# Kernel tuning notes

Measured on AMD Instinct MI355X. Metric: run time of the kernel, lower is better.

The kernel has to match this reference:

```python
import jax
import jax.numpy as jnp
from jax import lax
import numpy as np

D_MODEL = 2048
BATCH = 4
SEQ = 4096
DEPTH = 2

GRID_W = 64
CTX_LEN = 256
MIX_WIDTH = D_MODEL

RET_WIDTH = D_MODEL // 4
RET_HEAD_DIM = 128
RET_HEADS = RET_WIDTH // RET_HEAD_DIM
RET_CHUNK = 128
RET_GN_EPS = 1e-5

MLA_WIDTH = D_MODEL // 2
MLA_V = 128
MLA_HEADS = MLA_WIDTH // MLA_V
MLA_NOPE = 128
MLA_ROPE = 64
Q_LORA = D_MODEL // 4
KV_LORA = D_MODEL // 8
ATTN_BLOCK = 128
ROPE_BASE = 10000.0
MLA_SCALE = (MLA_NOPE + MLA_ROPE) ** -0.5

RWKV_WIDTH = D_MODEL // 4
RWKV_HEAD = 64
RWKV_HEADS = RWKV_WIDTH // RWKV_HEAD
RWKV_LORA = 64
RWKV_FEAT = 3 * RWKV_WIDTH + 4 * RWKV_LORA
RWKV_GN_EPS = 64e-5

IN_WIDTHS = (RET_WIDTH, RET_WIDTH, RET_WIDTH, RET_WIDTH,
             Q_LORA, KV_LORA, MLA_ROPE, MLA_WIDTH,
             RWKV_FEAT, RWKV_WIDTH)
N_IN = sum(IN_WIDTHS)

ALPHA = (2 * DEPTH) ** 0.25
OUT_INIT = (8 * DEPTH) ** -0.25
LN_EPS = 1e-5
RMS_EPS = 1e-6
F32 = jnp.float32


def split_cols(p, widths):
    out, start = [], 0
    for w in widths:
        out.append(p[..., start:start + w])
        start += w
    return out


def layer_norm(x, g, b, eps=LN_EPS):
    xf = x.astype(F32)
    mu = jnp.mean(xf, -1, keepdims=True)
    var = jnp.mean(jnp.square(xf - mu), -1, keepdims=True)
    return ((xf - mu) * lax.rsqrt(var + eps)).astype(x.dtype) * g + b


def rms_norm(x, g, eps=RMS_EPS):
    xf = x.astype(F32)
    return (xf * lax.rsqrt(jnp.mean(jnp.square(xf), -1, keepdims=True) + eps)).astype(x.dtype) * g


def head_group_norm(y, g, n_heads, eps):
    shp = y.shape
    yh = y.reshape(shp[:-1] + (n_heads, shp[-1] // n_heads)).astype(F32)
    mu = jnp.mean(yh, -1, keepdims=True)
    var = jnp.mean(jnp.square(yh - mu), -1, keepdims=True)
    return ((yh - mu) * lax.rsqrt(var + eps)).reshape(shp).astype(y.dtype) * g


def axial_rope(x, row, col):
    nf = MLA_ROPE // 4
    inv = ROPE_BASE ** (-jnp.arange(nf, dtype=F32) / nf)
    extra = (1,) * (x.ndim - 3)

    def rot(xh, pos):
        ang = pos.astype(F32)[:, None] * inv[None, :]
        ang = ang.reshape((ang.shape[0],) + extra + (nf,))
        cos, sin = jnp.cos(ang).astype(x.dtype), jnp.sin(ang).astype(x.dtype)
        x1, x2 = xh[..., :nf], xh[..., nf:]
        return jnp.concatenate([x1 * cos - x2 * sin, x2 * cos + x1 * sin], -1)

    half = MLA_ROPE // 2
    return jnp.concatenate([rot(x[..., :half], row), rot(x[..., half:], col)], -1)


def bidir_concat(a_ctx, a_lat):
    fwd = jnp.concatenate([a_ctx, a_lat], axis=1)
    bwd = jnp.concatenate([jnp.flip(a_ctx, 1), jnp.flip(a_lat, 1)], axis=1)
    return jnp.stack([fwd, bwd], 0)


def bidir_merge(y, n_ctx):
    y_ctx = y[0, :, :n_ctx] + jnp.flip(y[1, :, :n_ctx], 1)
    y_lat = y[0, :, n_ctx:] + jnp.flip(y[1, :, n_ctx:], 1)
    return y_ctx, y_lat


def centred_shift(p, mu):
    prev = jnp.pad(p[:, :-1], ((0, 0), (1, 0), (0, 0)))
    nxt = jnp.pad(p[:, 1:], ((0, 0), (0, 1), (0, 0)))
    return p + mu[0] * (prev - p) + mu[1] * (nxt - p)


def retention_bidir(q, k, v, decay_logit):
    out_dtype = q.dtype
    q, k, v = (t.astype(F32) for t in (q, k, v))
    n_dir, bsz, length, n_h, dh = q.shape
    C = RET_CHUNK
    nc = length // C
    k = k * dh ** -0.5
    q, k, v = (t.reshape(n_dir, bsz, nc, C, n_h, dh) for t in (q, k, v))
    log_g = jax.nn.log_sigmoid(decay_logit.astype(F32))
    i = jnp.arange(C, dtype=F32)
    rel = i[:, None] - i[None, :]
    dmask = jnp.where(rel >= 0, jnp.exp(jnp.maximum(rel, 0.0)[None, None] * log_g[:, :, None, None]), 0.0)
    s = jnp.einsum('dbnihe,dbnjhe->dbnhij', q, k) * dmask[:, None, None]
    intra = jnp.einsum('dbnhij,dbnjhe->dbnihe', s, v)
    zeta = jnp.exp((C - 1 - i)[None, :] * log_g[:, :, None])
    xi = jnp.exp((i + 1)[None, :] * log_g[:, :, None])
    u = jnp.einsum('dbnjhk,dhj,dbnjhv->ndbhkv', k, zeta, v)
    g_chunk = jnp.exp(C * log_g)[:, None, :, None, None]

    def step(state, u_n):
        return state * g_chunk + u_n, state

    _, s_prev = lax.scan(step, jnp.zeros(u.shape[1:], F32), u)
    cross = jnp.einsum('dbnihk,dhi,ndbhkv->dbnihv', q, xi, s_prev)
    return (intra + cross).reshape(n_dir, bsz, length, n_h * dh).astype(out_dtype)


def mla_attend(q_nope, q_rope, k_nope, k_rope, v):
    s = jnp.einsum('bqhd,bkhd->bhqk', q_nope, k_nope) + jnp.einsum('bqhr,bkr->bhqk', q_rope, k_rope)
    p = jax.nn.softmax(s.astype(F32) * MLA_SCALE, axis=-1).astype(v.dtype)
    return jnp.einsum('bhqk,bkhd->bqhd', p, v)


def rwkv7_bidir(r, k, v, w_lora, a_lora, w0, w2, a0, a2, k_k, k_a):
    out_dtype = r.dtype
    r, k, v, w_lora, a_lora = (t.astype(F32) for t in (r, k, v, w_lora, a_lora))
    n_dir, bsz, length, width = r.shape
    w_in_d = jnp.stack([w_lora[0, ..., :RWKV_LORA], w_lora[1, ..., RWKV_LORA:]])
    a_in_d = jnp.stack([a_lora[0, ..., :RWKV_LORA], a_lora[1, ..., RWKV_LORA:]])
    w_log = -jax.nn.softplus(-(w0[:, None, None] + jnp.einsum('dblr,drc->dblc', jnp.tanh(w_in_d), w2))) - 0.5
    decay = jnp.exp(-jnp.exp(w_log))
    a_rate = jax.nn.sigmoid(a0[:, None, None] + jnp.einsum('dblr,drc->dblc', a_in_d, a2))
    heads = lambda t: t.reshape(n_dir, bsz, length, RWKV_HEADS, RWKV_HEAD)
    kk = heads(k * k_k)
    kk = kk / jnp.maximum(jnp.sqrt(jnp.sum(jnp.square(kk), -1, keepdims=True)), 1e-12)
    k_eff = k * (1.0 + (a_rate - 1.0) * k_a)
    xs = tuple(jnp.moveaxis(t, 2, 0) for t in
               (heads(r), heads(decay), heads(k_eff), heads(v), -kk, kk * heads(a_rate)))

    def step(state, inp):
        r_t, w_t, k_t, v_t, a_t, b_t = inp
        sa = jnp.einsum('dbhvk,dbhk->dbhv', state, a_t)
        state = state * w_t[..., None, :] + sa[..., :, None] * b_t[..., None, :] + v_t[..., :, None] * k_t[..., None, :]
        return state, jnp.einsum('dbhvk,dbhk->dbhv', state, r_t)

    state0 = jnp.zeros((n_dir, bsz, RWKV_HEADS, RWKV_HEAD, RWKV_HEAD), F32)
    _, y = lax.scan(step, state0, xs)
    return jnp.moveaxis(y, 0, 2).reshape(n_dir, bsz, length, width).astype(out_dtype)


def mix_layer(x_lat, x_ctx, c, c_ctx, row, col, need_ctx, w_ada, b_ada, w_in, ret_decay_logit, ret_gn_g,
              mla_q_norm_g, mla_w_uq, mla_kv_norm_g, mla_w_ukv, rwkv_shift_mu, rwkv_w0, rwkv_w2, rwkv_a0,
              rwkv_a2, rwkv_k_k, rwkv_k_a, rwkv_r_k, rwkv_gn_g, w_out, ln_g, ln_b):
    bsz, n_lat = x_lat.shape[:2]
    n_ctx = x_ctx.shape[1]
    shift, scale, gate = jnp.split(jax.nn.silu(c) @ w_ada + b_ada, 3, axis=-1)
    shift_c, scale_c, gate_c = jnp.split(jax.nn.silu(c_ctx) @ w_ada + b_ada, 3, axis=-1)
    h_lat = x_lat * (1.0 + scale[:, None]) + shift[:, None]
    h_ctx = x_ctx * (1.0 + scale_c) + shift_c
    p_lat = split_cols(h_lat @ w_in, IN_WIDTHS)
    p_ctx = split_cols(h_ctx @ w_in, IN_WIDTHS)

    ret_seq = [bidir_concat(p_ctx[j], p_lat[j]).reshape(2, bsz, n_ctx + n_lat, RET_HEADS, RET_HEAD_DIM)
               for j in range(3)]
    ret_c, ret_l = bidir_merge(retention_bidir(ret_seq[0], ret_seq[1], ret_seq[2], ret_decay_logit), n_ctx)

    def ret_out(y, g):
        return head_group_norm(y, ret_gn_g, RET_HEADS, RET_GN_EPS) * jax.nn.silu(g)

    def q_heads(cq):
        q = (rms_norm(cq, mla_q_norm_g) @ mla_w_uq).reshape(cq.shape[:2] + (MLA_HEADS, MLA_NOPE + MLA_ROPE))
        return q[..., :MLA_NOPE], q[..., MLA_NOPE:]

    def kv_heads(ckv):
        kv = (rms_norm(ckv, mla_kv_norm_g) @ mla_w_ukv).reshape(ckv.shape[:2] + (MLA_HEADS, MLA_NOPE + MLA_V))
        return kv[..., :MLA_NOPE], kv[..., MLA_NOPE:]

    kn_c, v_c = kv_heads(p_ctx[5])
    kr_c = p_ctx[6]
    kn_l, v_l = kv_heads(p_lat[5])
    kr_l = axial_rope(p_lat[6], row, col)
    kn_all = jnp.concatenate([kn_c, kn_l], 1)
    kr_all = jnp.concatenate([kr_c, kr_l], 1)
    v_all = jnp.concatenate([v_c, v_l], 1)
    qn_l, qr_l = q_heads(p_lat[4])
    qr_l = axial_rope(qr_l, row, col)
    n_blk = n_lat // ATTN_BLOCK

    def to_blocks(t):
        return jnp.moveaxis(t.reshape((bsz, n_blk, ATTN_BLOCK) + t.shape[2:]), 1, 0)

    mla_l = lax.map(lambda qb: mla_attend(qb[0], qb[1], kn_all, kr_all, v_all), (to_blocks(qn_l), to_blocks(qr_l)))
    mla_l = jnp.moveaxis(mla_l, 0, 1).reshape(bsz, n_lat, MLA_WIDTH)

    feat_c = centred_shift(p_ctx[8], rwkv_shift_mu)
    feat_l = centred_shift(p_lat[8], rwkv_shift_mu)
    rw_seq = split_cols(bidir_concat(feat_c, feat_l), (RWKV_WIDTH,) * 3 + (2 * RWKV_LORA,) * 2)
    rw_c, rw_l = bidir_merge(rwkv7_bidir(rw_seq[0], rw_seq[1], rw_seq[2], rw_seq[3], rw_seq[4], rwkv_w0, rwkv_w2,
                                         rwkv_a0, rwkv_a2, rwkv_k_k, rwkv_k_a), n_ctx)

    def rwkv_out(y, feat, g):
        r_, k_, v_ = split_cols(feat, (RWKV_WIDTH,) * 3)
        shp = r_.shape[:-1] + (RWKV_HEADS, RWKV_HEAD)
        bonus = jnp.sum((r_ * k_).reshape(shp) * rwkv_r_k, -1, keepdims=True) * v_.reshape(shp)
        return (head_group_norm(y, rwkv_gn_g, RWKV_HEADS, RWKV_GN_EPS) + bonus.reshape(r_.shape)) * jax.nn.silu(g)

    def merge(ret_y, mla_y, rw_y, p, feat):
        return jnp.concatenate([ret_out(ret_y, p[3]), mla_y * jax.nn.silu(p[7]), rwkv_out(rw_y, feat, p[9])], -1) @ w_out

    x_lat_new = layer_norm(ALPHA * x_lat + gate[:, None] * merge(ret_l, mla_l, rw_l, p_lat, feat_l), ln_g, ln_b)
    if not need_ctx:
        return x_lat_new, x_ctx
    qn_c, qr_c = q_heads(p_ctx[4])
    mla_c = mla_attend(qn_c, qr_c, kn_c, kr_c, v_c).reshape(bsz, n_ctx, MLA_WIDTH)
    x_ctx_new = layer_norm(ALPHA * x_ctx + gate_c * merge(ret_c, mla_c, rw_c, p_ctx, feat_c), ln_g, ln_b)
# ... rest of the reference not shown
```

## Files before the change

### kernel.hip

```cpp
#include <hip/hip_runtime.h>
#include <hip/hip_cooperative_groups.h>
#include <cstdio>
namespace cg = cooperative_groups;

#define DI __device__ __forceinline__
typedef unsigned short u16;
using bf16x8 = __attribute__((ext_vector_type(8))) short;
using s16x4 = __attribute__((ext_vector_type(4))) short;
using f32x16 = __attribute__((ext_vector_type(16))) float;
using f32x4 = __attribute__((ext_vector_type(4))) float;
using u32x4 = __attribute__((ext_vector_type(4))) unsigned;
using u32x2 = __attribute__((ext_vector_type(2))) unsigned;
using f32x2 = __attribute__((ext_vector_type(2))) float;
#define MFMA(a, b, c) __builtin_amdgcn_mfma_f32_32x32x16_bf16((a), (b), (c), 0, 0, 0)

constexpr int DM = 2048, NIN = 6208, NLAT = 16384, NTOK = 17408, LPOS = 4352;
constexpr int NTHR = 512;
constexpr size_t LDS_BYTES = 149504;
constexpr float ALPHA = 1.4142135623730951f;
constexpr float QSCALE = 0.07216878364870323f * 1.4426950408889634f;

struct KP {
  const float *x, *c, *ctx, *c_ctx, *w_ada, *b_ada, *w_in, *ret_logit, *ret_gn, *q_g, *w_uq, *kv_g, *w_ukv, *mu, *w0, *w2, *a0,
      *a2, *k_k, *k_a, *r_k, *rw_gn, *w_out, *ln_g, *ln_b;
  float* out;
  u16 *P, *H, *Q, *Kn, *Vt, *Kr, *Yret, *Yrw, *WinT, *WuqT, *WukvT, *WoutT, *W2T, *A2T;
  float *X1c, *mod;
  unsigned* cnt;
};

DI int otid() { int t = threadIdx.x; asm volatile("" : "+v"(t)); return t; }
DI int obid() { int t = blockIdx.x; asm volatile("" : "+s"(t)); return t; }
template <int CTRL> DI float dppf(float v) {
  return __builtin_bit_cast(float, __builtin_amdgcn_update_dpp(0, __builtin_bit_cast(int, v), CTRL, 0xf, 0xf, true));
}
DI float sum8(float x) { x += dppf<0xB1>(x); x += dppf<0x4E>(x); x += dppf<0x141>(x); return x; }
DI float sum16(float x) { x += dppf<0xB1>(x); x += dppf<0x4E>(x); x += dppf<0x141>(x); x += dppf<0x140>(x); return x; }
DI float bf2f(u16 v) { return __uint_as_float(((unsigned)v) << 16); }
DI float bflo(unsigned v) { return __uint_as_float(v << 16); }
DI float bfhi(unsigned v) { return __uint_as_float(v & 0xffff0000u); }
DI u16 f2bf(float a) { __bf16 r = (__bf16)a; return __builtin_bit_cast(u16, r); }
DI unsigned pk2(float a, float b) {
  typedef __bf16 bf2 __attribute__((ext_vector_type(2)));
  typedef float f2 __attribute__((ext_vector_type(2)));
  f2 v = {a, b};
  bf2 r = __builtin_convertvector(v, bf2);
  return __builtin_bit_cast(unsigned, r);
}
DI int crow(int reg, int h) { return (reg & 3) + 8 * (reg >> 2) + 4 * h; }
DI float silu(float x) { return x / (1.f + __expf(-x)); }
DI void unpack8(const bf16x8& v, float* f) {
  u32x4 u = __builtin_bit_cast(u32x4, v);
#pragma unroll
  for (int i = 0; i < 4; ++i) { f[2 * i] = bflo(u[i]); f[2 * i + 1] = bfhi(u[i]); }
}
DI bf16x8 pack8(const float* f) {
  u32x4 u;
#pragma unroll
  for (int i = 0; i < 4; ++i) u[i] = pk2(f[2 * i], f[2 * i + 1]);
  return __builtin_bit_cast(bf16x8, u);
}
DI bf16x8 ld8(const u16* p) { return *(const bf16x8*)p; }
DI bf16x8 zero8() { bf16x8 z = {0, 0, 0, 0, 0, 0, 0, 0}; return z; }
DI f32x16 zero16() { f32x16 z; for (int i = 0; i < 16; ++i) z[i] = 0.f; return z; }
DI s16x4 trread(const u16* p) {
  return __builtin_amdgcn_ds_read_tr16_b64_v4i16((s16x4 __attribute__((address_space(3)))*)(p));
}
DI bf16x8 cat4(s16x4 lo, s16x4 hi) { return __builtin_shufflevector(lo, hi, 0, 1, 2, 3, 4, 5, 6, 7); }
DI void rope_cs(int pos, int i, float& cs, float& sn) {
  float inv = exp2f(-(float)i * (13.287712379549449f / 16.f));
  float rev = (float)pos * inv * 0.15915494309189535f;
  rev -= floorf(rev);
  cs = __builtin_amdgcn_cosf(rev);
  sn = __builtin_amdgcn_sinf(rev);
}

DI void transpose_item(const float* src, u16* dst, int K, int N, int kt, int nt, char* smem) {
  float* tile = (float*)smem;
  const int tid = otid();
  __syncthreads();
  {
    const int kk = tid >> 4, n4 = tid & 15;
#pragma unroll
    for (int i = 0; i < 2; ++i) {
      const int k = kk + 32 * i;
      f32x4 v = *(const f32x4*)(src + (size_t)(kt * 64 + k) * N + nt * 64 + n4 * 4);
      tile[k * 65 + n4 * 4 + 0] = v[0]; tile[k * 65 + n4 * 4 + 1] = v[1];
      tile[k * 65 + n4 * 4 + 2] = v[2]; tile[k * 65 + n4 * 4 + 3] = v[3];
    }
  }
  __syncthreads();
  {
    const int n = tid >> 3, k8 = tid & 7;
    float f[8];
#pragma unroll
    for (int j = 0; j < 8; ++j) f[j] = tile[(k8 * 8 + j) * 65 + n];
    *(bf16x8*)(dst + (size_t)(nt * 64 + n) * K + kt * 64 + k8 * 8) = pack8(f);
  }
}

DI void convert_weights(const KP& p, int layer, char* smem) {
  const int n_in = 32 * 97, n_uq = 8 * 24, n_ukv = 4 * 32, n_out = 32 * 32, n_lora = 8;
  const int total = n_in + n_uq + n_ukv + n_out + 4 * n_lora;
  for (int it = obid(); it < total; it += gridDim.x) {
    int i = it;
    if (i < n_in) { transpose_item(p.w_in + (size_t)layer * DM * NIN, p.WinT, DM, NIN, i / 97, i % 97, smem); continue; }
    i -= n_in;
    if (i < n_uq) { transpose_item(p.w_uq + (size_t)layer * 512 * 1536, p.WuqT, 512, 1536, i / 24, i % 24, smem); continue; }
    i -= n_uq;
    if (i < n_ukv) { transpose_item(p.w_ukv + (size_t)layer * 256 * 2048, p.WukvT, 256, 2048, i / 32, i % 32, smem); continue; }
    i -= n_ukv;
    if (i < n_out) { transpose_item(p.w_out + (size_t)layer * DM * DM, p.WoutT, DM, DM, i / 32, i % 32, smem); continue; }
    i -= n_out;
    {
      const int which = i / (2 * n_lora), r = i % (2 * n_lora), d = r / n_lora, nt = r % n_lora;
      const float* src = (which ? p.a2 : p.w2) + ((size_t)layer * 2 + d) * 64 * 512;
      u16* dst = (which ? p.A2T : p.W2T) + (size_t)d * 512 * 64;
      transpose_item(src, dst, 64, 512, 0, nt, smem);
    }
  }
}

DI void mod_phase(const KP& p, char* smem) {
  float* sc = (float*)smem;
  float* red = sc + 5 * 2048;
  const int tid = otid();
  __syncthreads();
  for (int i = tid; i < 5 * 2048; i += NTHR) {
    float v = i < 4 * 2048 ? p.c[i] : p.c_ctx[i - 4 * 2048];
    sc[i] = silu(v);
  }
  __syncthreads();
  const int kg = tid >> 5, col = tid & 31;
  for (int it = obid(); it < 384; it += gridDim.x) {
    const int layer = it / 192, j = (it % 192) * 32 + col;
    const float* w = p.w_ada + (size_t)layer * DM * 6144 + j;
    float acc[5] = {0.f, 0.f, 0.f, 0.f, 0.f};
    for (int k = kg * 128; k < kg * 128 + 128; ++k) {
      float wv = w[(size_t)k * 6144];
#pragma unroll
      for (int r = 0; r < 5; ++r) acc[r] += sc[r * 2048 + k] * wv;
    }
#pragma unroll
    for (int r = 0; r < 5; ++r) red[(kg * 5 + r) * 32 + col] = acc[r];
    __syncthreads();
    if (tid < 160) {
      const int r = tid >> 5;
      float s = p.b_ada[(size_t)layer * 6144 + j];
      for (int g = 0; g < 16; ++g) s += red[(g * 5 + r) * 32 + col];
      p.mod[((size_t)layer * 5 + r) * 6144 + j] = s;
    }
    __syncthreads();
  }
}

DI void h0_phase(const KP& p) {
  const int lane = otid() & 63, w = otid() >> 6;
  for (int row = obid() * 8 + w; row < NTOK; row += gridDim.x * 8) {
    const float* src = row < NLAT ? p.x + (size_t)row * DM : p.ctx + (size_t)(row - NLAT) * DM;
    const int bb = row < NLAT ? (row >> 12) : 4;
    const float* md = p.mod + (size_t)bb * 6144;
#pragma unroll
    for (int i = 0; i < 8; ++i) {
      const int c = (i * 64 + lane) * 4;
      f32x4 v = *(const f32x4*)(src + c), sh = *(const f32x4*)(md + c), scl = *(const f32x4*)(md + 2048 + c);
      u32x2 o;
      o[0] = pk2(v[0] * (1.f + scl[0]) + sh[0], v[1] * (1.f + scl[1]) + sh[1]);
      o[1] = pk2(v[2] * (1.f + scl[2]) + sh[2], v[3] * (1.f + scl[3]) + sh[3]);
      *(u32x2*)(p.H + (size_t)row * DM + c) = o;
    }
  }
}

DI void gemm_tile(const KP& p, int mode, int layer, int m0, int n0, char* smem) {
  constexpr int STG = 512 * 72;
  u16* base = (u16*)smem;
  float* rs = (float*)(base + 2 * STG);
  const int tid = otid(), lane = tid & 63, w = tid >> 6, wm = w >> 2, wn = w & 3, l31 = lane & 31, h = lane >> 5;
  const u16* A; const u16* Bt; const float* gv = nullptr; int lda, K, N;
  if (mode == 0) { A = p.H; lda = DM; K = DM; N = NIN; Bt = p.WinT; }
  else if (mode == 1) { A = p.P + 2048; lda = NIN; K = 512; N = 1536; Bt = p.WuqT; gv = p.q_g + layer * 512; }
  else if (mode == 2) { A = p.P + 2560; lda = NIN; K = 256; N = 2048; Bt = p.WukvT; gv = p.kv_g + layer * 256; }
  else { A = p.H; lda = DM; K = DM; N = DM; Bt = p.WoutT; }
  const bool xf = (mode == 1 || mode == 2);
  const bool active = (n0 + wn * 64) < N;
  __syncthreads();
  if (xf) {
    const int r = tid >> 1, part = tid & 1;
    const u16* src = A + (size_t)(m0 + r) * lda + part * (K >> 1);
    float ss = 0.f;
    for (int i = 0; i < (K >> 1); i += 8) {
      float f[8]; unpack8(ld8(src + i), f);
#pragma unroll
      for (int j = 0; j < 8; ++j) ss += f[j] * f[j];
    }
    ss += __shfl_xor(ss, 1);
    if (!part) rs[r] = rsqrtf(ss / (float)K + 1e-6f);
    __syncthreads();
  }
  f32x16 acc[4][2];
#pragma unroll
  for (int i = 0; i < 4; ++i)
#pragma unroll
    for (int j = 0; j < 2; ++j) acc[i][j] = zero16();
  bf16x8 ra[4], rb[4];
  const int arow = tid >> 3, ac = tid & 7;
  auto loadg = [&](int k0) {
#pragma unroll
    for (int i = 0; i < 4; ++i) {
      const int row = arow + 64 * i;
      bf16x8 v = ld8(A + (size_t)(m0 + row) * lda + k0 + ac * 8);
      if (xf) {
        float f[8]; unpack8(v, f);
        const float sc = rs[row];
        f32x4 g0 = *(const f32x4*)(gv + k0 + ac * 8), g1 = *(const f32x4*)(gv + k0 + ac * 8 + 4);
#pragma unroll
        for (int j = 0; j < 4; ++j) { f[j] *= sc * g0[j]; f[4 + j] *= sc * g1[j]; }
        v = pack8(f);
      }
      ra[i] = v;
    }
#pragma unroll
    for (int i = 0; i < 4; ++i) {
      int nrow = n0 + arow + 64 * i;
      nrow = nrow < N ? nrow : N - 1;
      rb[i] = ld8(Bt + (size_t)nrow * K + k0 + ac * 8);
    }
  };
  auto stage = [&](int buf) {
    u16* As = base + buf * STG;
    u16* Bs = As + 256 * 72;
#pragma unroll
    for (int i = 0; i < 4; ++i) *(bf16x8*)(As + (arow + 64 * i) * 72 + ac * 8) = ra[i];
#pragma unroll
    for (int i = 0; i < 4; ++i) *(bf16x8*)(Bs + (arow + 64 * i) * 72 + ac * 8) = rb[i];
  };
  loadg(0);
  stage(0);
  __syncthreads();
  const int nk = K >> 6;
  for (int kt = 0; kt < nk; ++kt) {
    const u16* As = base + (kt & 1) * STG;
    const u16* Bs = As + 256 * 72;
    if (kt + 1 < nk) loadg((kt + 1) * 64);
    if (active) {
#pragma unroll
      for (int ks = 0; ks < 4; ++ks) {
        bf16x8 bfr[2], afr[4];
#pragma unroll
        for (int ni = 0; ni < 2; ++ni) bfr[ni] = ld8(Bs + (wn * 64 + ni * 32 + l31) * 72 + ks * 16 + h * 8);
#pragma unroll
        for (int mi = 0; mi < 4; ++mi) afr[mi] = ld8(As + (wm * 128 + mi * 32 + l31) * 72 + ks * 16 + h * 8);
#pragma unroll
        for (int mi = 0; mi < 4; ++mi)
#pragma unroll
          for (int ni = 0; ni < 2; ++ni) acc[mi][ni] = MFMA(afr[mi], bfr[ni], acc[mi][ni]);
      }
    }
    if (kt + 1 < nk) stage((kt + 1) & 1);
    __syncthreads();
  }
#pragma unroll
  for (int mi = 0; mi < 4; ++mi)
#pragma unroll
    for (int ni = 0; ni < 2; ++ni) {
      const int cb = n0 + wn * 64 + ni * 32;
      if (cb >= N) continue;
      const int col = cb + l31;
      const int rb0 = m0 + wm * 128 + mi * 32;
      const f32x16& a = acc[mi][ni];
      if (mode == 0) {
#pragma unroll
        for (int r = 0; r < 16; ++r) p.P[(size_t)(rb0 + crow(r, h)) * NIN + col] = f2bf(a[r]);
      } else if (mode == 1) {
        const int dd = cb % 192;
        const bool rope = (dd >= 128) && (rb0 < NLAT);
        const int part = (dd - 128) >> 5;
#pragma unroll
        for (int r = 0; r < 16; ++r) {
          const int row = rb0 + crow(r, h);
          float v = a[r] * QSCALE;
          if (rope) {
            const int t = row & 4095;
            const int pos = part ? (t & 63) : (t >> 6);
            float cs, sn; rope_cs(pos, l31 & 15, cs, sn);
            const float pr = __shfl_xor(v, 16);
            v = (l31 < 16) ? (v * cs - pr * sn) : (v * cs + pr * sn);
          }
          p.Q[(size_t)row * 1536 + col] = f2bf(v);
        }
      } else if (mode == 2) {
        const int head = col >> 8, dd = col & 255;
#pragma unroll
        for (int g = 0; g < 4; ++g) {
          const int row = rb0 + 8 * g + 4 * h;
          int b, pos;
          if (row < NLAT) { b = row >> 12; pos = 256 + (row & 4095); } else { b = (row - NLAT) >> 8; pos = (row - NLAT) & 255; }
          if (dd < 128) {
#pragma unroll
            for (int j = 0; j < 4; ++j) p.Kn[((size_t)(b * 8 + head) * LPOS + pos + j) * 128 + dd] = f2bf(a[4 * g + j]);
          } else {
            u32x2 o; o[0] = pk2(a[4 * g], a[4 * g + 1]); o[1] = pk2(a[4 * g + 2], a[4 * g + 3]);
            *(u32x2*)(p.Vt + ((size_t)(b * 8 + head) * 128 + (dd - 128)) * LPOS + pos) = o;
          }
        }
      } else {
#pragma unroll
        for (int r = 0; r < 16; ++r) {
          const int row = rb0 + crow(r, h);
          const int bb = row < NLAT ? (row >> 12) : 4;
          const float gate = p.mod[((size_t)layer * 5 + bb) * 6144 + 4096 + col];
          float xv;
          float* dst;
          if (row < NLAT) {
            dst = p.out + (size_t)row * DM + col;
            xv = layer == 0 ? p.x[(size_t)row * DM + col] : *dst;
          } else {
            dst = p.X1c + (size_t)(row - NLAT) * DM + col;
            xv = p.ctx[(size_t)(row - NLAT) * DM + col];
          }
          *dst = ALPHA * xv + gate * a[r];
        }
      }
    }
}

DI void krope_item(const KP& p, int it) {
  const int tid = otid(), tok = tid >> 6, dim = tid & 63;
  const int row = it * 8 + tok;
  const u16* src = p.P + (size_t)row * NIN + 2816;
  float v = bf2f(src[dim]);
  int b, pos;
  if (row < NLAT) {
    const float pr = bf2f(src[dim ^ 16]);
    const int t = row & 4095, part = dim >> 5;
    const int ps = part ? (t & 63) : (t >> 6);
    float cs, sn; rope_cs(ps, dim & 15, cs, sn);
    v = ((dim & 31) < 16) ? (v * cs - pr * sn) : (v * cs + pr * sn);
    b = row >> 12; pos = 256 + t;
  } else { b = (row - NLAT) >> 8; pos = (row - NLAT) & 255; }
  p.Kr[((size_t)b * LPOS + pos) * 64 + dim] = f2bf(v);
}

DI void attn_item(const KP& p, int qrow0, int b, int hd, int nkeys, char* smem) {
  constexpr int STG = 64 * 200 + 128 * 72;
  u16* base = (u16*)smem;
  const int tid = otid(), lane = tid & 63, w = tid >> 6, l31 = lane & 31, h = lane >> 5;
  const int qrow = qrow0 + 32 * w + l31;
  bf16x8 qf[12];
  {
    const u16* qp = p.Q + (size_t)qrow * 1536 + hd * 192 + 8 * h;
#pragma unroll
    for (int ks = 0; ks < 12; ++ks) qf[ks] = ld8(qp + 16 * ks);
  }
  f32x16 o[4];
#pragma unroll
  for (int i = 0; i < 4; ++i) o[i] = zero16();
  float m = -1e30f, lsum = 0.f;
  const u16* kn = p.Kn + (size_t)(b * 8 + hd) * LPOS * 128;
  const u16* kr = p.Kr + (size_t)b * LPOS * 64;
  const u16* vt = p.Vt + (size_t)(b * 8 + hd) * 128 * LPOS;
  int kkey[3], kc[3];
#pragma unroll
  for (int i = 0; i < 3; ++i) { const int idx = tid + NTHR * i; kkey[i] = idx / 24; kc[i] = idx % 24; }
  bf16x8 rk[3], rv[2];
  auto loadg = [&](int kt0) {
#pragma unroll
    for (int i = 0; i < 3; ++i) {
      const u16* src = kc[i] < 16 ? kn + (size_t)(kt0 + kkey[i]) * 128 + kc[i] * 8 : kr + (size_t)(kt0 + kkey[i]) * 64 + (kc[i] - 16) * 8;
      rk[i] = ld8(src);
    }
#pragma unroll
    for (int i = 0; i < 2; ++i) {
      const int idx = tid + NTHR * i, dd = idx >> 3, c = idx & 7;
      rv[i] = ld8(vt + (size_t)dd * LPOS + kt0 + c * 8);
    }
  };
  auto stage = [&](int buf) {
    u16* Ksm = base + buf * STG;
    u16* Vsm = Ksm + 64 * 200;
#pragma unroll
    for (int i = 0; i < 3; ++i) *(bf16x8*)(Ksm + kkey[i] * 200 + kc[i] * 8) = rk[i];
#pragma unroll
    for (int i = 0; i < 2; ++i) {
      const int idx = tid + NTHR * i, dd = idx >> 3, c = idx & 7;
      u32x4 u = __builtin_bit_cast(u32x4, rv[i]);
      u32x2 lo = {u[0], u[1]}, hi = {u[2], u[3]};
      u16* dst = Vsm + dd * 72 + 16 * (c >> 1) + 4 * (c & 1);
      *(u32x2*)dst = lo;
      *(u32x2*)(dst + 8) = hi;
    }
  };
  __syncthreads();
  loadg(0);
  stage(0);
  __syncthreads();
  const int ntile = nkeys >> 6;
  for (int t = 0; t < ntile; ++t) {
    const u16* Ksm = base + (t & 1) * STG;
    const u16* Vsm = Ksm + 64 * 200;
    if (t + 1 < ntile) loadg((t + 1) * 64);
    f32x16 s[2];
#pragma unroll
    for (int kt = 0; kt < 2; ++kt) {
      s[kt] = zero16();
#pragma unroll
      for (int ks = 0; ks < 12; ++ks) {
        bf16x8 a = ld8(Ksm + (kt * 32 + l31) * 200 + ks * 16 + h * 8);
        s[kt] = MFMA(a, qf[ks], s[kt]);
        if ((ks & 3) == 3) asm volatile("" ::: "memory");
      }
    }
    float mx = s[0][0];
#pragma unroll
    for (int r = 0; r < 16; ++r) { mx = fmaxf(mx, s[0][r]); mx = fmaxf(mx, s[1][r]); }
    mx = fmaxf(mx, __shfl_xor(mx, 32));
    const float mnew = fmaxf(m, mx);
    const float alpha = __builtin_amdgcn_exp2f(m - mnew);
    m = mnew;
    float ps = 0.f;
#pragma unroll
    for (int kt = 0; kt < 2; ++kt)
#pragma unroll
      for (int r = 0; r < 16; ++r) { float e = __builtin_amdgcn_exp2f(s[kt][r] - mnew); s[kt][r] = e; ps += e; }
    lsum = lsum * alpha + ps;
#pragma unroll
    for (int dt = 0; dt < 4; ++dt)
#pragma unroll
      for (int r = 0; r < 16; ++r) o[dt][r] *= alpha;
#pragma unroll
    for (int kt = 0; kt < 2; ++kt)
#pragma unroll
      for (int sI = 0; sI < 2; ++sI) {
        u32x4 pu;
#pragma unroll
        for (int j = 0; j < 4; ++j) pu[j] = pk2(s[kt][8 * sI + 2 * j], s[kt][8 * sI + 2 * j + 1]);
        const bf16x8 pb = __builtin_bit_cast(bf16x8, pu);
        const int kb = kt * 32 + sI * 16 + 8 * h;
#pragma unroll
        for (int dt = 0; dt < 4; ++dt) o[dt] = MFMA(ld8(Vsm + (dt * 32 + l31) * 72 + kb), pb, o[dt]);
        asm volatile("" ::: "memory");
      }
    if (t + 1 < ntile) stage((t + 1) & 1);
    __syncthreads();
// ... 137 lines not shown
      const bf16x8 a = cat4(trread(kp), trread(kp + 8 * 136));
#pragma unroll
      for (int vi = 0; vi < 2; ++vi) {
        const u16* vp = Vs + jb * 136 + 32 * (2 * vh + vi) + 16 * blk + 4 * p4;
        const bf16x8 bfr = cat4(trread(vp), trread(vp + 8 * 136));
        st[vi] = MFMA(a, bfr, st[vi]);
      }
    }
    __syncthreads();
#pragma unroll
    for (int vi = 0; vi < 2; ++vi)
#pragma unroll
      for (int g = 0; g < 4; ++g) {
        const int v = 32 * (2 * vh + vi) + l31, k0 = 32 * kt + 8 * g + 4 * h;
        u32x2 ov;
        ov[0] = pk2(st[vi][4 * g], st[vi][4 * g + 1]);
        ov[1] = pk2(st[vi][4 * g + 2], st[vi][4 * g + 3]);
        *(u32x2*)(Sts + v * 136 + k0) = ov;
      }
  }
}

DI void rwkv_chain(const KP& p, int layer, int item, char* smem) {
  const int chain = item >> 1, vhalf = item & 1;
  const int d = chain >> 5, b = (chain >> 3) & 3, hd = chain & 7;
  float* buf = (float*)smem;
  u16* twS = (u16*)(smem + 98304);
  u16* alS = twS + 32 * 72;
  const int tid = otid(), lane = tid & 63, w = tid >> 6, l31 = lane & 31, h = lane >> 5;
  auto geom = [&](int cc, int& o0, int& len, size_t& rbase) {
    const int j0 = 32 * cc;
    const bool isctx = j0 < 256;
    len = isctx ? 256 : 4096;
    if (d == 0) o0 = isctx ? j0 : j0 - 256; else o0 = isctx ? (224 - j0) : (4064 - (j0 - 256));
    rbase = isctx ? (size_t)(NLAT + b * 256) : (size_t)(b * 4096);
  };
  __syncthreads();
  if (w >= 4) {
    const int pt = tid - 256;
    const int pw = w - 4, mat = pw >> 1, nh = pw & 1;
    bf16x8 bw[4];
    const int n = hd * 64 + nh * 32 + l31;
    {
      const u16* wT = (mat ? p.A2T : p.W2T) + ((size_t)d * 512 + n) * 64 + 8 * h;
#pragma unroll
      for (int ks = 0; ks < 4; ++ks) bw[ks] = ld8(wT + 16 * ks);
    }
    const float c0 = (mat ? p.a0 : p.w0)[((size_t)layer * 2 + d) * 512 + n];
    const int tok = pt >> 3, c8 = pt & 7;
    int colg[5];
    colg[0] = 3904 + hd * 64 + c8 * 8; colg[1] = 4416 + hd * 64 + c8 * 8; colg[2] = 4928 + hd * 64 + c8 * 8;
    colg[3] = 5440 + d * 64 + c8 * 8; colg[4] = 5568 + d * 64 + c8 * 8;
    const float* mu0 = p.mu + (size_t)layer * 2 * 1792;
    const float* mu1 = mu0 + 1792;
    float m0[5][8], m1[5][8], kkc[8], kac[8];
#pragma unroll
    for (int g = 0; g < 5; ++g)
#pragma unroll
      for (int j = 0; j < 8; ++j) { m0[g][j] = mu0[colg[g] - 3904 + j]; m1[g][j] = mu1[colg[g] - 3904 + j]; }
#pragma unroll
    for (int j = 0; j < 8; ++j) { kkc[j] = p.k_k[layer * 512 + hd * 64 + c8 * 8 + j]; kac[j] = p.k_a[layer * 512 + hd * 64 + c8 * 8 + j]; }
    bf16x8 raw[5][3];
    auto loadraw = [&](int cc) {
      int o0, len; size_t rbase; geom(cc, o0, len, rbase);
      const int o = o0 + tok;
#pragma unroll
      for (int g = 0; g < 5; ++g) {
        const u16* src = p.P + (rbase + o) * NIN + colg[g];
        raw[g][1] = ld8(src);
        raw[g][0] = o > 0 ? ld8(src - NIN) : zero8();
        raw[g][2] = o < len - 1 ? ld8(src + NIN) : zero8();
      }
    };
    loadraw(0);
    for (int cn = 0; cn < 137; ++cn) {
      float* bbase = buf + (cn & 1) * 32 * 384;
      float* bb = bbase + tok * 384;
      if (cn < 136) {
#pragma unroll
        for (int g = 0; g < 5; ++g) {
          float cur[8], prv[8], nxt[8], sh[8];
          unpack8(raw[g][1], cur); unpack8(raw[g][0], prv); unpack8(raw[g][2], nxt);
#pragma unroll
          for (int j = 0; j < 8; ++j) sh[j] = cur[j] + m0[g][j] * (prv[j] - cur[j]) + m1[g][j] * (nxt[j] - cur[j]);
          if (g < 3) {
            float* dst = bb + (g == 0 ? 0 : g == 1 ? 128 : 320) + c8 * 8;
            *(f32x4*)dst = f32x4{sh[0], sh[1], sh[2], sh[3]};
            *(f32x4*)(dst + 4) = f32x4{sh[4], sh[5], sh[6], sh[7]};
          } else if (g == 3) {
#pragma unroll
            for (int j = 0; j < 8; ++j) sh[j] = 1.f - 2.f / (1.f + __expf(2.f * sh[j]));
            *(bf16x8*)(twS + tok * 72 + c8 * 8) = pack8(sh);
          } else {
            *(bf16x8*)(alS + tok * 72 + c8 * 8) = pack8(sh);
          }
        }
      }
      __syncthreads();
      if (cn + 1 < 136) loadraw(cn + 1);
      if (cn < 136) {
        const u16* X = mat ? alS : twS;
        f32x16 acc = zero16();
#pragma unroll
        for (int ks = 0; ks < 4; ++ks) acc = MFMA(ld8(X + l31 * 72 + ks * 16 + h * 8), bw[ks], acc);
        const int ch = nh * 32 + l31;
#pragma unroll
        for (int r = 0; r < 16; ++r) {
          const int tk = crow(r, h);
          const float sg = 1.f / (1.f + __expf(-(c0 + acc[r])));
          if (mat == 0) bbase[tk * 384 + 64 + ch] = __expf(-0.6065306597126334f * sg);
          else bbase[tk * 384 + 256 + ch] = sg;
        }
      }
      __syncthreads();
      if (cn < 136) {
        float kk[8], kr[8], ar[8];
        float ss = 0.f;
        {
          f32x4 k0 = *(const f32x4*)(bb + 128 + c8 * 8), k1 = *(const f32x4*)(bb + 132 + c8 * 8);
          f32x4 a0 = *(const f32x4*)(bb + 256 + c8 * 8), a1 = *(const f32x4*)(bb + 260 + c8 * 8);
#pragma unroll
          for (int j = 0; j < 4; ++j) { kr[j] = k0[j]; kr[4 + j] = k1[j]; ar[j] = a0[j]; ar[4 + j] = a1[j]; }
        }
#pragma unroll
        for (int j = 0; j < 8; ++j) { kk[j] = kr[j] * kkc[j]; ss += kk[j] * kk[j]; }
        ss = sum8(ss);
        const float inv = 1.f / fmaxf(sqrtf(ss), 1e-12f);
        float oa[8], ob[8], ok[8];
#pragma unroll
        for (int j = 0; j < 8; ++j) {
          const float kkn = kk[j] * inv;
          oa[j] = -kkn; ob[j] = kkn * ar[j]; ok[j] = kr[j] * (1.f + (ar[j] - 1.f) * kac[j]);
        }
        *(f32x4*)(bb + 192 + c8 * 8) = f32x4{oa[0], oa[1], oa[2], oa[3]}; *(f32x4*)(bb + 196 + c8 * 8) = f32x4{oa[4], oa[5], oa[6], oa[7]};
        *(f32x4*)(bb + 256 + c8 * 8) = f32x4{ob[0], ob[1], ob[2], ob[3]}; *(f32x4*)(bb + 260 + c8 * 8) = f32x4{ob[4], ob[5], ob[6], ob[7]};
        *(f32x4*)(bb + 128 + c8 * 8) = f32x4{ok[0], ok[1], ok[2], ok[3]}; *(f32x4*)(bb + 132 + c8 * 8) = f32x4{ok[4], ok[5], ok[6], ok[7]};
      }
      __syncthreads();
    }
  } else {
    const int kq = lane & 15, vrow = 32 * vhalf + 8 * w + 2 * (lane >> 4);
    float S0[4], S1[4];
#pragma unroll
    for (int i = 0; i < 4; ++i) { S0[i] = 0.f; S1[i] = 0.f; }
    for (int c = -1; c < 136; ++c) {
      int o0 = 0, len; size_t rbase = 0;
      if (c >= 0) geom(c, o0, len, rbase);
      const float* bbase = buf + (c & 1) * 32 * 384;
      u16* yp = p.Yrw + ((size_t)d * NTOK + rbase + o0) * 512 + hd * 64 + vrow;
#pragma unroll 1
      for (int part = 0; part < 3; ++part) {
        if (c >= 0) {
          const int s0 = part == 0 ? 0 : part == 1 ? 12 : 22, s1 = part == 0 ? 12 : part == 1 ? 22 : 32;
          f32x4 A[5], Bq[5];
          f32x2 va, vb;
          auto ldstep = [&](int s, f32x4 (&R)[5], f32x2& vv) {
            const int i = d ? 31 - s : s;
            const float* t = bbase + i * 384 + 4 * kq;
#pragma unroll
            for (int q = 0; q < 5; ++q) R[q] = *(const f32x4*)(t + 64 * q);
            vv = *(const f32x2*)(bbase + i * 384 + 320 + vrow);
          };
          auto step = [&](const f32x4 (&R)[5], f32x2 vv, int s) {
            const int i = d ? 31 - s : s;
            float sa0 = (S0[0] * R[3][0] + S0[1] * R[3][1]) + (S0[2] * R[3][2] + S0[3] * R[3][3]);
            float sa1 = (S1[0] * R[3][0] + S1[1] * R[3][1]) + (S1[2] * R[3][2] + S1[3] * R[3][3]);
            sa0 = sum16(sa0); sa1 = sum16(sa1);
            float y0 = 0.f, y1 = 0.f;
#pragma unroll
            for (int k = 0; k < 4; ++k) {
              S0[k] = S0[k] * R[1][k] + (sa0 * R[4][k] + vv[0] * R[2][k]);
              S1[k] = S1[k] * R[1][k] + (sa1 * R[4][k] + vv[1] * R[2][k]);
              y0 += S0[k] * R[0][k]; y1 += S1[k] * R[0][k];
            }
            y0 = sum16(y0); y1 = sum16(y1);
            if (kq == 0) *(unsigned*)(yp + (size_t)i * 512) = pk2(y0, y1);
          };
          ldstep(s0, A, va);
          for (int s = s0; s < s1; s += 2) {
            ldstep(s + 1, Bq, vb);
            step(A, va, s);
            if (s + 2 < s1) ldstep(s + 2, A, va);
            step(Bq, vb, s + 1);
          }
        }
        __syncthreads();
      }
    }
  }
}

DI void merge_phase(const KP& p, int layer, int M) {
  const int lane = otid() & 63, w = otid() >> 6;
  const float* mu0 = p.mu + (size_t)layer * 2 * 1792;
  const float* mu1 = mu0 + 1792;
  for (int row = obid() * 8 + w; row < M; row += gridDim.x * 8) {
    const int ch0 = lane * 8;
    {
      float y0[8], y1[8], y[8];
      unpack8(ld8(p.Yret + (size_t)row * 512 + ch0), y0);
      unpack8(ld8(p.Yret + ((size_t)NTOK + row) * 512 + ch0), y1);
      float s = 0.f;
#pragma unroll
      for (int j = 0; j < 8; ++j) { y[j] = y0[j] + y1[j]; s += y[j]; }
      s += __shfl_xor(s, 1); s += __shfl_xor(s, 2); s += __shfl_xor(s, 4); s += __shfl_xor(s, 8);
      const float mean = s * (1.f / 128.f);
      float v = 0.f;
#pragma unroll
      for (int j = 0; j < 8; ++j) { const float dlt = y[j] - mean; v += dlt * dlt; }
      v += __shfl_xor(v, 1); v += __shfl_xor(v, 2); v += __shfl_xor(v, 4); v += __shfl_xor(v, 8);
      const float rstd = rsqrtf(v * (1.f / 128.f) + 1e-5f);
      float gt[8], o[8];
      unpack8(ld8(p.P + (size_t)row * NIN + 1536 + ch0), gt);
#pragma unroll
      for (int j = 0; j < 8; ++j) o[j] = (y[j] - mean) * rstd * p.ret_gn[layer * 512 + ch0 + j] * silu(gt[j]);
      *(bf16x8*)(p.H + (size_t)row * DM + ch0) = pack8(o);
    }
    {
      float y0[8], y1[8], y[8];
      unpack8(ld8(p.Yrw + (size_t)row * 512 + ch0), y0);
      unpack8(ld8(p.Yrw + ((size_t)NTOK + row) * 512 + ch0), y1);
      float s = 0.f;
#pragma unroll
      for (int j = 0; j < 8; ++j) { y[j] = y0[j] + y1[j]; s += y[j]; }
      s += __shfl_xor(s, 1); s += __shfl_xor(s, 2); s += __shfl_xor(s, 4);
      const float mean = s * (1.f / 64.f);
      float v = 0.f;
#pragma unroll
      for (int j = 0; j < 8; ++j) { const float dlt = y[j] - mean; v += dlt * dlt; }
      v += __shfl_xor(v, 1); v += __shfl_xor(v, 2); v += __shfl_xor(v, 4);
      const float rstd = rsqrtf(v * (1.f / 64.f) + 64e-5f);
      int o, len;
      if (row < NLAT) { o = row & 4095; len = 4096; } else { o = (row - NLAT) & 255; len = 256; }
      float f[3][8];
#pragma unroll
      for (int g = 0; g < 3; ++g) {
        const int col = 3904 + 512 * g + ch0;
        const u16* src = p.P + (size_t)row * NIN + col;
        float cur[8], prv[8], nxt[8];
        unpack8(ld8(src), cur);
        if (o > 0) unpack8(ld8(src - NIN), prv); else { for (int j = 0; j < 8; ++j) prv[j] = 0.f; }
        if (o < len - 1) unpack8(ld8(src + NIN), nxt); else { for (int j = 0; j < 8; ++j) nxt[j] = 0.f; }
#pragma unroll
        for (int j = 0; j < 8; ++j) {
          const float m0v = mu0[col - 3904 + j], m1v = mu1[col - 3904 + j];
          f[g][j] = cur[j] + m0v * (prv[j] - cur[j]) + m1v * (nxt[j] - cur[j]);
        }
      }
      float rk = 0.f;
#pragma unroll
      for (int j = 0; j < 8; ++j) rk += f[0][j] * f[1][j] * p.r_k[layer * 512 + ch0 + j];
      rk += __shfl_xor(rk, 1); rk += __shfl_xor(rk, 2); rk += __shfl_xor(rk, 4);
      float gt[8], ov[8];
      unpack8(ld8(p.P + (size_t)row * NIN + 5696 + ch0), gt);
#pragma unroll
      for (int j = 0; j < 8; ++j)
        ov[j] = ((y[j] - mean) * rstd * p.rw_gn[layer * 512 + ch0 + j] + rk * f[2][j]) * silu(gt[j]);
      *(bf16x8*)(p.H + (size_t)row * DM + 1536 + ch0) = pack8(ov);
    }
  }
}

DI void ln_phase(const KP& p, int layer, int M) {
  const int lane = otid() & 63, w = otid() >> 6;
  const float* g = p.ln_g + layer * DM;
  const float* bb_ = p.ln_b + layer * DM;
  for (int row = obid() * 8 + w; row < M; row += gridDim.x * 8) {
    float* ptr = row < NLAT ? p.out + (size_t)row * DM : p.X1c + (size_t)(row - NLAT) * DM;
    f32x4 v[8];
    float s = 0.f;
#pragma unroll
    for (int i = 0; i < 8; ++i) { v[i] = *(const f32x4*)(ptr + (i * 64 + lane) * 4); s += v[i][0] + v[i][1] + v[i][2] + v[i][3]; }
#pragma unroll
    for (int o = 1; o < 64; o <<= 1) s += __shfl_xor(s, o);
    const float mean = s * (1.f / 2048.f);
    float q = 0.f;
#pragma unroll
    for (int i = 0; i < 8; ++i)
#pragma unroll
      for (int j = 0; j < 4; ++j) { const float dlt = v[i][j] - mean; q += dlt * dlt; }
#pragma unroll
    for (int o = 1; o < 64; o <<= 1) q += __shfl_xor(q, o);
    const float rstd = rsqrtf(q * (1.f / 2048.f) + 1e-5f);
    const int bidx = row < NLAT ? (row >> 12) : 4;
    const float* md = p.mod + ((size_t)5 + bidx) * 6144;
#pragma unroll
    for (int i = 0; i < 8; ++i) {
      const int c = (i * 64 + lane) * 4;
      f32x4 gg = *(const f32x4*)(g + c), bbv = *(const f32x4*)(bb_ + c), y;
#pragma unroll
      for (int j = 0; j < 4; ++j) y[j] = (v[i][j] - mean) * rstd * gg[j] + bbv[j];
      *(f32x4*)(ptr + c) = y;
      if (layer == 0) {
        f32x4 sh = *(const f32x4*)(md + c), scl = *(const f32x4*)(md + 2048 + c);
        u32x2 o;
        o[0] = pk2(y[0] * (1.f + scl[0]) + sh[0], y[1] * (1.f + scl[1]) + sh[1]);
        o[1] = pk2(y[2] * (1.f + scl[2]) + sh[2], y[3] * (1.f + scl[3]) + sh[3]);
        *(u32x2*)(p.H + (size_t)row * DM + c) = o;
      }
    }
  }
}

__global__ void __launch_bounds__(NTHR) hybrid_block_megakernel(KP p) {
  extern __shared__ __attribute__((aligned(16))) char smem[];
  cg::grid_group grid = cg::this_grid();
  __shared__ int s_item;
  const int tid = otid();

  if (obid() == 0 && tid < 8) p.cnt[tid] = 0u;
  mod_phase(p, smem);
  convert_weights(p, 0, smem);
  grid.sync();
  h0_phase(p);
  grid.sync();

  for (int layer = 0; layer < 2; ++layer) {
    const int Mq = layer == 0 ? NTOK : NLAT;
    for (int it = obid(); it < 68 * 25; it += gridDim.x) {
      const int nt = it / 68, mt = it % 68;
      gemm_tile(p, 0, layer, mt * 256, nt * 256, smem);
    }
    grid.sync();
    {
      const int n_uq = (Mq / 256) * 6, n_ukv = 68 * 8, n_kr = NTOK / 8;
      for (int it = obid(); it < n_uq + n_ukv + n_kr; it += gridDim.x) {
        if (it < n_uq) gemm_tile(p, 1, layer, (it / 6) * 256, (it % 6) * 256, smem);
        else if (it < n_uq + n_ukv) { const int i = it - n_uq; gemm_tile(p, 2, layer, (i / 8) * 256, (i % 8) * 256, smem); }
        else krope_item(p, it - n_uq - n_ukv);
      }
    }
    grid.sync();
    {
      for (int ch = obid(); ch < 160; ch += gridDim.x) {
        if (ch < 128) rwkv_chain(p, layer, ch, smem); else ret_chain(p, layer, ch - 128, smem);
      }
      const int n_att = layer == 0 ? 512 + 32 : 512;
      while (true) {
        __syncthreads();
        if (tid == 0) s_item = (int)atomicAdd(&p.cnt[layer], 1u);
        __syncthreads();
        const int it = s_item;
        if (it >= n_att) break;
        if (it < 512) {
          const int b = it >> 7, hd = (it >> 4) & 7, qb = it & 15;
          attn_item(p, b * 4096 + qb * 256, b, hd, LPOS, smem);
        } else {
          const int i = it - 512, b = i >> 3, hd = i & 7;
          attn_item(p, NLAT + b * 256, b, hd, 256, smem);
        }
      }
    }
    grid.sync();
    merge_phase(p, layer, Mq);
    grid.sync();
    for (int it = obid(); it < (Mq / 256) * 8; it += gridDim.x) {
      const int nt = it % 8, mt = it / 8;
      gemm_tile(p, 3, layer, mt * 256, nt * 256, smem);
    }
    grid.sync();
    ln_phase(p, layer, Mq);
    if (layer == 0) {
      convert_weights(p, 1, smem);
      grid.sync();
    }
  }
}

extern "C" void kernel_launch(void* const* d_in, const int* in_sizes, int n_in, void* d_out, int out_size, void* d_ws,
                              size_t ws_size, hipStream_t stream) {
  static int grid_blocks = 0;
  if (!grid_blocks) {
    int dev = 0, cus = 0, per_cu = 0;
    hipGetDevice(&dev);
    hipDeviceGetAttribute(&cus, hipDeviceAttributeMultiprocessorCount, dev);
    hipFuncSetAttribute((const void*)hybrid_block_megakernel, hipFuncAttributeMaxDynamicSharedMemorySize, (int)LDS_BYTES);
    hipOccupancyMaxActiveBlocksPerMultiprocessor(&per_cu, hybrid_block_megakernel, NTHR, LDS_BYTES);
    if (per_cu > 1) per_cu = 1;
    grid_blocks = cus * per_cu;
  }
  KP p{};
  const float* const* in = (const float* const*)d_in;
  p.x = in[0]; p.c = in[1]; p.ctx = in[2]; p.c_ctx = in[3]; p.w_ada = in[4]; p.b_ada = in[5]; p.w_in = in[6];
  p.ret_logit = in[7]; p.ret_gn = in[8]; p.q_g = in[9]; p.w_uq = in[10]; p.kv_g = in[11]; p.w_ukv = in[12]; p.mu = in[13];
  p.w0 = in[14]; p.w2 = in[15]; p.a0 = in[16]; p.a2 = in[17]; p.k_k = in[18]; p.k_a = in[19]; p.r_k = in[20]; p.rw_gn = in[21];
  p.w_out = in[22]; p.ln_g = in[23]; p.ln_b = in[24];
  p.out = (float*)d_out;
  char* ws = (char*)d_ws;
  size_t off = 0;
  auto take = [&](size_t bytes) { char* r = ws + off; off += (bytes + 255) & ~(size_t)255; return r; };
  p.P = (u16*)take((size_t)NTOK * NIN * 2);
  p.H = (u16*)take((size_t)NTOK * DM * 2);
  p.Q = (u16*)take((size_t)NTOK * 1536 * 2);
  p.Kn = (u16*)take((size_t)4 * 8 * LPOS * 128 * 2);
  p.Vt = (u16*)take((size_t)4 * 8 * 128 * LPOS * 2);
  p.Kr = (u16*)take((size_t)4 * LPOS * 64 * 2);
  p.Yret = (u16*)take((size_t)2 * NTOK * 512 * 2);
  p.Yrw = (u16*)take((size_t)2 * NTOK * 512 * 2);
  p.WinT = (u16*)take((size_t)NIN * DM * 2);
  p.WuqT = (u16*)take((size_t)1536 * 512 * 2);
  p.WukvT = (u16*)take((size_t)2048 * 256 * 2);
  p.WoutT = (u16*)take((size_t)DM * DM * 2);
  p.W2T = (u16*)take((size_t)2 * 512 * 64 * 2);
  p.A2T = (u16*)take((size_t)2 * 512 * 64 * 2);
  p.X1c = (float*)take((size_t)1024 * DM * 4);
  p.mod = (float*)take((size_t)2 * 5 * 6144 * 4);
  p.cnt = (unsigned*)take(256);
  if (off > ws_size) { fprintf(stderr, "workspace too small: need %zu have %zu\n", off, ws_size); return; }
  void* args[] = {&p};
  hipError_t e = hipLaunchCooperativeKernel((void*)hybrid_block_megakernel, dim3(grid_blocks), dim3(NTHR), args, LDS_BYTES, stream);
  if (e != hipSuccess) fprintf(stderr, "cooperative launch failed: %s (grid %d)\n", hipGetErrorString(e), grid_blocks);
}
```

Before: 5.255 ms.

## Replace grid.sync with hierarchical per-XCD barrier and batch ada weight loads

Replaces most cooperative-groups grid syncs with a two-level barrier: blocks first arrive on a counter for their XCD, then the last arriver per XCD joins a top-level counter. This targets the cost of all blocks contending on one global atomic at each phase boundary. The barrier adds spin timeouts, a host-side memset of the counter area and reliance on the hardware XCC id register, so correctness depends on the fences and the counter logic. The modulation GEMV also loads 16 weight values per iteration before accumulating, to expose more memory-level parallelism.

After: 5.065 ms. 3.6% less time.

```diff
diff --git a/kernel.hip b/kernel.hip
--- a/kernel.hip
+++ b/kernel.hip
@@ -136,10 +136,14 @@
     const int layer = it / 192, j = (it % 192) * 32 + col;
     const float* w = p.w_ada + (size_t)layer * DM * 6144 + j;
     float acc[5] = {0.f, 0.f, 0.f, 0.f, 0.f};
-    for (int k = kg * 128; k < kg * 128 + 128; ++k) {
-      float wv = w[(size_t)k * 6144];
-#pragma unroll
-      for (int r = 0; r < 5; ++r) acc[r] += sc[r * 2048 + k] * wv;
+    for (int k = kg * 128; k < kg * 128 + 128; k += 16) {
+      float wv[16];
+#pragma unroll
+      for (int u = 0; u < 16; ++u) wv[u] = w[(size_t)(k + u) * 6144];
+#pragma unroll
+      for (int u = 0; u < 16; ++u)
+#pragma unroll
+        for (int r = 0; r < 5; ++r) acc[r] += sc[r * 2048 + k + u] * wv[u];
     }
 #pragma unroll
     for (int r = 0; r < 5; ++r) red[(kg * 5 + r) * 32 + col] = acc[r];
@@ -883,18 +887,91 @@
   }
 }
 
+#define XB_TMO      128
+#define XB_XCNT(j)  (256  + 64 * (j))
+#define XB_XSUB(j)  (1280 + 64 * (j))
+#define XB_XGEN(j)  (2304 + 64 * (j))
+#define XB_TOP      3328
+#define XB_TOPGEN   3392
+#define XCD_BAR_WORDS 3456
+#define XB_SPIN_CAP (1u << 18)
+#define LAS __attribute__((address_space(3)))
+
+__device__ __forceinline__ unsigned xb_ld(unsigned* p)              { return __hip_atomic_load(p, __ATOMIC_RELAXED, __HIP_MEMORY_SCOPE_AGENT); }
+__device__ __forceinline__ unsigned xb_add(unsigned* p, unsigned v) { return __hip_atomic_fetch_add(p, v, __ATOMIC_RELAXED, __HIP_MEMORY_SCOPE_AGENT); }
+__device__ __forceinline__ unsigned xb_xcc_id() { return (unsigned)__builtin_amdgcn_s_getreg((3 << 11) | 20) & 0xFu; }
+#define XB_SPIN(cond, bar) do { unsigned _sp = 0; while (cond) { __builtin_amdgcn_s_sleep(1); \
+    if ((++_sp & 255u) == 0u) { if (xb_ld(&(bar)[XB_TMO])) break; if (_sp > XB_SPIN_CAP) { atomicAdd(&(bar)[XB_TMO], 1u); break; } } } } while (0)
+
+struct XcdBarrier {
+    unsigned* bar; unsigned x;
+    volatile LAS unsigned* st;
+};
+
+__device__ __forceinline__ XcdBarrier xcd_barrier_post(unsigned* bar, volatile LAS unsigned* st) {
+    XcdBarrier b; b.bar = bar; b.x = xb_xcc_id(); b.st = st;
+    if (threadIdx.x == 0) (void)xb_add(&bar[XB_XCNT(b.x)], 1u);
+    return b;
+}
+__device__ __forceinline__ void xcd_barrier_complete(unsigned* bar, unsigned x, unsigned& nloc, unsigned& nx) {
+    const unsigned G = gridDim.x * gridDim.y * gridDim.z;
+    unsigned sum, cnt, mine, sp = 0u;
+    for (;;) {
+        sum = 0u; cnt = 0u; mine = 0u;
+#pragma unroll
+        for (unsigned j = 0; j < 16; ++j) { const unsigned c = xb_ld(&bar[XB_XCNT(j)]); sum += c; cnt += (c > 0u) ? 1u : 0u; mine = (j == x) ? c : mine; }
+        if (sum == G) break;
+        __builtin_amdgcn_s_sleep(1);
+        if ((++sp & 255u) == 0u) { if (xb_ld(&bar[XB_TMO])) break; if (sp > XB_SPIN_CAP) { atomicAdd(&bar[XB_TMO], 1u); break; } }
+    }
+    nloc = mine > 0u ? mine : 1u; nx = cnt > 0u ? cnt : 1u;
+}
+
+__device__ __forceinline__ void xcd_barrier(const XcdBarrier& b) {
+    asm volatile("s_waitcnt vmcnt(0)" ::: "memory");
+    __syncthreads();
+    if (threadIdx.x == 0) {
+        unsigned* bar = b.bar;
+        __builtin_amdgcn_s_waitcnt(0);
+        unsigned nloc = b.st[0], nx = b.st[1];
+        if (nloc == 0u) { xcd_barrier_complete(bar, b.x, nloc, nx); b.st[0] = nloc; b.st[1] = nx; }
+        const unsigned old = xb_add(&bar[XB_XSUB(b.x)], 1u);
+        const unsigned gen = old / nloc;
+        if (old + 1u == (gen + 1u) * nloc) {
+            __builtin_amdgcn_fence(__ATOMIC_RELEASE, "agent");
+            asm volatile("s_waitcnt vmcnt(0)" ::: "memory");
+            const unsigned og = xb_add(&bar[XB_TOP], 1u);
+            const unsigned tg = og / nx;
+            if (og + 1u == (tg + 1u) * nx) xb_add(&bar[XB_TOPGEN], 1u);
+            else XB_SPIN(xb_ld(&bar[XB_TOPGEN]) == tg, bar);
+            __builtin_amdgcn_fence(__ATOMIC_ACQUIRE, "agent");
+            xb_add(&bar[XB_XGEN(b.x)], 1u);
+            asm volatile("s_waitcnt vmcnt(0)" ::: "memory");
+        } else {
+            XB_SPIN(xb_ld(&bar[XB_XGEN(b.x)]) == gen, bar);
+            __builtin_amdgcn_fence(__ATOMIC_ACQUIRE, "agent");
+            asm volatile("s_waitcnt vmcnt(0)" ::: "memory");
+        }
+    }
+    __syncthreads();
+}
+
+
 __global__ void __launch_bounds__(NTHR) hybrid_block_megakernel(KP p) {
   extern __shared__ __attribute__((aligned(16))) char smem[];
   cg::grid_group grid = cg::this_grid();
   __shared__ int s_item;
   const int tid = otid();
-
-  if (obid() == 0 && tid < 8) p.cnt[tid] = 0u;
+  __shared__ uint4 xb_words;
+  if (threadIdx.x == 0) xb_words = make_uint4(0u, 0u, 0u, 0u);
+  __syncthreads();
+  const XcdBarrier xb = xcd_barrier_post(p.cnt + 128, (volatile LAS unsigned*)&xb_words);
+
   mod_phase(p, smem);
   convert_weights(p, 0, smem);
   grid.sync();
   h0_phase(p);
-  grid.sync();
+  xcd_barrier(xb);
 
   for (int layer = 0; layer < 2; ++layer) {
     const int Mq = layer == 0 ? NTOK : NLAT;
@@ -902,7 +979,7 @@
       const int nt = it / 68, mt = it % 68;
       gemm_tile(p, 0, layer, mt * 256, nt * 256, smem);
     }
-    grid.sync();
+    xcd_barrier(xb);
     {
       const int n_uq = (Mq / 256) * 6, n_ukv = 68 * 8, n_kr = NTOK / 8;
       for (int it = obid(); it < n_uq + n_ukv + n_kr; it += gridDim.x) {
@@ -911,7 +988,7 @@
         else krope_item(p, it - n_uq - n_ukv);
       }
     }
-    grid.sync();
+    xcd_barrier(xb);
     {
       for (int ch = obid(); ch < 160; ch += gridDim.x) {
         if (ch < 128) rwkv_chain(p, layer, ch, smem); else ret_chain(p, layer, ch - 128, smem);
@@ -932,18 +1009,18 @@
         }
       }
     }
-    grid.sync();
+    xcd_barrier(xb);
     merge_phase(p, layer, Mq);
-    grid.sync();
+    xcd_barrier(xb);
     for (int it = obid(); it < (Mq / 256) * 8; it += gridDim.x) {
       const int nt = it % 8, mt = it / 8;
       gemm_tile(p, 3, layer, mt * 256, nt * 256, smem);
     }
-    grid.sync();
+    xcd_barrier(xb);
     ln_phase(p, layer, Mq);
     if (layer == 0) {
       convert_weights(p, 1, smem);
-      grid.sync();
+      xcd_barrier(xb);
     }
   }
 }
@@ -986,8 +1063,9 @@
   p.A2T = (u16*)take((size_t)2 * 512 * 64 * 2);
   p.X1c = (float*)take((size_t)1024 * DM * 4);
   p.mod = (float*)take((size_t)2 * 5 * 6144 * 4);
-  p.cnt = (unsigned*)take(256);
+  p.cnt = (unsigned*)take(512 + XCD_BAR_WORDS * 4);
   if (off > ws_size) { fprintf(stderr, "workspace too small: need %zu have %zu\n", off, ws_size); return; }
+  hipMemsetAsync(p.cnt, 0, 512 + XCD_BAR_WORDS * 4, stream);
   void* args[] = {&p};
   hipError_t e = hipLaunchCooperativeKernel((void*)hybrid_block_megakernel, dim3(grid_blocks), dim3(NTHR), args, LDS_BYTES, stream);
   if (e != hipSuccess) fprintf(stderr, "cooperative launch failed: %s (grid %d)\n", hipGetErrorString(e), grid_blocks);
```
